# Performance work log

Hardware: AMD Instinct MI355X
Metric: run time of the kernel (lower is better)

The kernel has to match this reference:

```python
import jax
import jax.numpy as jnp
from jax import lax
import numpy as np

D_MODEL = 2048
BATCH = 8
SEQ = 2048
DEPTH = 1

D_RNN = D_MODEL
LRU_BLOCKS = 16
LRU_BLOCK_DIM = D_RNN // LRU_BLOCKS
CONV_WIDTH = 4
LRU_C = 8.0
N_HEADS = 16
HEAD_DIM = 128
N_KV_GROUPS = 4
HEADS_PER_GROUP = N_HEADS // N_KV_GROUPS
Q_WIDTH = N_HEADS * HEAD_DIM
KV_WIDTH = N_KV_GROUPS * HEAD_DIM
CMP_STRIDE = 16
CMP_BLOCK = 2 * CMP_STRIDE
SLC_BLOCK = 64
N_SELECT = 16
WINDOW = 512
WIN_Q_BLOCK = 128
SLC_Q_BLOCK = 32
ROPE_THETA = 500000.0
ROPE_DIM = HEAD_DIM // 4
D_FF = 5632
NORM_EPS = 1e-6
N_ADA = 9
SPLIT_SIZES = (D_RNN, D_RNN, Q_WIDTH, 6 * KV_WIDTH, 3 * N_HEADS, 2 * D_MODEL)
IN_WIDTH = 2 * D_RNN + Q_WIDTH + 6 * KV_WIDTH + 3 * N_HEADS + 2 * D_MODEL
NEG = -1e30


def rms_norm(x, g):
    x32 = x.astype(jnp.float32)
    y = x32 * lax.rsqrt(jnp.mean(x32 * x32, axis=-1, keepdims=True) + NORM_EPS)
    return (y * g.astype(jnp.float32)).astype(x.dtype)


def modulate(h, shift, scale):
    return h * (1 + scale[:, None, :]) + shift[:, None, :]


def swiglu(u, w_gate, w_up, w_down):
    return (jax.nn.silu(u @ w_gate) * (u @ w_up)) @ w_down


def masked_softmax(s, mask):
    p = jax.nn.softmax(jnp.where(mask, s, NEG), axis=-1)
    return jnp.where(mask, p, 0.0)


def partial_rope(t, cos, sin):
    half = ROPE_DIM // 2
    c = cos[None, :, None, :].astype(t.dtype)
    s = sin[None, :, None, :].astype(t.dtype)
    t1 = t[..., :half]
    t2 = t[..., half:ROPE_DIM]
    return jnp.concatenate([t1 * c - t2 * s, t2 * c + t1 * s, t[..., ROPE_DIM:]], axis=-1)


def rglru_branch(xa, ya, conv_w, conv_b, wr, br, wi, bi, lam):
    B, S, _ = xa.shape
    xc = lax.conv_general_dilated(
        xa, conv_w[:, None, :], window_strides=(1,), padding=[(CONV_WIDTH - 1, 0)],
        dimension_numbers=('NWC', 'WIO', 'NWC'), feature_group_count=D_RNN) + conv_b
    xb = xc.reshape(B, S, LRU_BLOCKS, LRU_BLOCK_DIM)
    r = jax.nn.sigmoid(jnp.einsum('bshi,hij->bshj', xb, wr).reshape(B, S, D_RNN) + br)
    i = jax.nn.sigmoid(jnp.einsum('bshi,hij->bshj', xb, wi).reshape(B, S, D_RNN) + bi)
    log_a = (-LRU_C * r.astype(jnp.float32)) * jax.nn.softplus(-lam.astype(jnp.float32))
    a = jnp.exp(log_a)
    b = jnp.sqrt(-jnp.expm1(2.0 * log_a)) * (i * xc).astype(jnp.float32)

    def combine(left, right):
        a1, b1 = left
        a2, b2 = right
        return a1 * a2, a2 * b1 + b2

    _, h = lax.associative_scan(combine, (a, b), axis=1)
    return h.astype(xa.dtype) * jax.nn.gelu(ya)


def compress(t, pe, w1, w2):
    B, G, S, dh = t.shape
    ch = t.reshape(B, G, S // CMP_STRIDE, CMP_STRIDE, dh)
    blocks = jnp.concatenate([ch[:, :, :-1], ch[:, :, 1:]], axis=3) + pe
    flat = blocks.reshape(B, G, blocks.shape[2], CMP_BLOCK * dh)
    return jax.nn.gelu(flat @ w1) @ w2


def nsa_branch(q, kv, gate_logits, cos, sin, pe_k, w1_k, w2_k, pe_v, w1_v, w2_v):
    B, S, _ = q.shape
    G, HPG, DH = N_KV_GROUPS, HEADS_PER_GROUP, HEAD_DIM
    scale = HEAD_DIM ** -0.5
    pos = jnp.arange(S)

    q = partial_rope(q.reshape(B, S, N_HEADS, DH), cos, sin)
    qg = q.reshape(B, S, G, HPG, DH).transpose(0, 2, 3, 1, 4)
    k_cmp, v_cmp, k_slc, v_slc, k_win, v_win = jnp.split(kv, 6, axis=-1)

    def kv_heads(t, rotate):
        t = t.reshape(B, S, G, DH)
        if rotate:
            t = partial_rope(t, cos, sin)
        return t.transpose(0, 2, 1, 3)

    k_cmp, k_slc, k_win = kv_heads(k_cmp, True), kv_heads(k_slc, True), kv_heads(k_win, True)
    v_cmp, v_slc, v_win = kv_heads(v_cmp, False), kv_heads(v_slc, False), kv_heads(v_win, False)

    kc = compress(k_cmp, pe_k, w1_k, w2_k)
    vc = compress(v_cmp, pe_v, w1_v, w2_v)
    n_cmp = kc.shape[2]
    cmp_start = jnp.arange(n_cmp) * CMP_STRIDE
    cmp_mask = (cmp_start + CMP_BLOCK - 1)[None, :] <= pos[:, None]
    s_cmp = jnp.einsum('bghsd,bgnd->bghsn', qg, kc, preferred_element_type=jnp.float32) * scale
    p_cmp = masked_softmax(s_cmp, cmp_mask)
    o_cmp = jnp.einsum('bghsn,bgnd->bghsd', p_cmp.astype(vc.dtype), vc)

    n_slc = S // SLC_BLOCK
    slc_start = jnp.arange(n_slc) * SLC_BLOCK
    overlap = ((cmp_start[:, None] < slc_start[None, :] + SLC_BLOCK)
               & (cmp_start[:, None] + CMP_BLOCK > slc_start[None, :])).astype(jnp.float32)
    imp = jnp.einsum('bghsn,nj->bgsj', p_cmp, overlap)
    cur = pos // SLC_BLOCK
    blk = jnp.arange(n_slc)
    forced = (blk[None, :] == 0) | (blk[None, :] == cur[:, None]) | (blk[None, :] == cur[:, None] - 1)
    causal_blk = slc_start[None, :] <= pos[:, None]
    imp = jnp.where(forced, jnp.inf, jnp.where(causal_blk, imp, -jnp.inf))
    n_sel = min(N_SELECT, n_slc)
    _, sel_idx = lax.top_k(imp, n_sel)

    kb = k_slc.reshape(B, G, n_slc, SLC_BLOCK, DH)
    vb = v_slc.reshape(B, G, n_slc, SLC_BLOCK, DH)
    nqc = S // SLC_Q_BLOCK
    q_chunks = qg.reshape(B, G, HPG, nqc, SLC_Q_BLOCK, DH).transpose(3, 0, 1, 2, 4, 5)
    idx_chunks = sel_idx.reshape(B, G, nqc, SLC_Q_BLOCK, n_sel).transpose(2, 0, 1, 3, 4)
    pos_chunks = pos.reshape(nqc, SLC_Q_BLOCK)
    gather = jax.vmap(jax.vmap(lambda blocks, ids: blocks[ids]))

    def slc_chunk(args):
        qc, ic, pc = args
        kg = gather(kb, ic)
        vg = gather(vb, ic)
        s = jnp.einsum('bghqd,bgqnld->bghqnl', qc, kg, preferred_element_type=jnp.float32) * scale
        kpos = ic[..., None] * SLC_BLOCK + jnp.arange(SLC_BLOCK)
        mask = (kpos <= pc[None, None, :, None, None]).reshape(B, G, 1, SLC_Q_BLOCK, n_sel * SLC_BLOCK)
        p = masked_softmax(s.reshape(B, G, HPG, SLC_Q_BLOCK, n_sel * SLC_BLOCK), mask)
        return jnp.einsum('bghqnl,bgqnld->bghqd', p.reshape(s.shape).astype(vg.dtype), vg)

    o_slc = lax.map(slc_chunk, (q_chunks, idx_chunks, pos_chunks))
    o_slc = o_slc.transpose(1, 2, 3, 0, 4, 5).reshape(B, G, HPG, S, DH)

    nqb = S // WIN_Q_BLOCK
    span = WINDOW + WIN_Q_BLOCK
    kp = jnp.pad(k_win, ((0, 0), (0, 0), (WINDOW, 0), (0, 0)))
    vp = jnp.pad(v_win, ((0, 0), (0, 0), (WINDOW, 0), (0, 0)))
    qb = qg.reshape(B, G, HPG, nqb, WIN_Q_BLOCK, DH).transpose(3, 0, 1, 2, 4, 5)

    def win_chunk(args):
        qc, b = args
        start = b * WIN_Q_BLOCK
        kw = lax.dynamic_slice_in_dim(kp, start, span, axis=2)
        vw = lax.dynamic_slice_in_dim(vp, start, span, axis=2)
        qpos = start + jnp.arange(WIN_Q_BLOCK)
        kpos = start - WINDOW + jnp.arange(span)
        mask = ((kpos[None, :] <= qpos[:, None]) & (kpos[None, :] > qpos[:, None] - WINDOW)
                & (kpos[None, :] >= 0))
        s = jnp.einsum('bghqd,bgkd->bghqk', qc, kw, preferred_element_type=jnp.float32) * scale
        p = masked_softmax(s, mask)
        return jnp.einsum('bghqk,bgkd->bghqd', p.astype(vw.dtype), vw)

    o_win = lax.map(win_chunk, (qb, jnp.arange(nqb)))
    o_win = o_win.transpose(1, 2, 3, 0, 4, 5).reshape(B, G, HPG, S, DH)

    g = jax.nn.sigmoid(gate_logits).reshape(B, S, G, HPG, 3).transpose(0, 2, 3, 1, 4)
    o = g[..., 0:1] * o_cmp + g[..., 1:2] * o_slc + g[..., 2:3] * o_win
    return o.transpose(0, 3, 1, 2, 4).reshape(B, S, Q_WIDTH)


def setup_inputs(seed: int = 0) -> dict:
    key = jax.random.key(seed)
    ks = jax.random.split(key, 33)
    f32 = jnp.float32

    def nrm(k, shape, scale):
        return jax.random.normal(k, shape, f32) * scale

    def gain(k):
        return 1.0 + 0.05 * jax.random.normal(k, (DEPTH, D_MODEL), f32)

    u = jax.random.uniform(ks[18], (DEPTH, D_RNN), f32, minval=0.9, maxval=0.999)
    p = u ** (1.0 / LRU_C)
    lam = jnp.log(p) - jnp.log1p(-p)
    return {
        "x": nrm(ks[0], (BATCH, SEQ, D_MODEL), 1.0),
        "c": nrm(ks[1], (BATCH, D_MODEL), 1.0),
        "w_ada": nrm(ks[2], (DEPTH, D_MODEL, N_ADA * D_MODEL), D_MODEL ** -0.5),
        "b_ada": nrm(ks[3], (DEPTH, N_ADA * D_MODEL), 0.02),
        "ffn1_pre_g": gain(ks[4]),
        "ffn1_post_g": gain(ks[5]),
        "ffn1_w_gate": nrm(ks[6], (DEPTH, D_MODEL, D_FF), D_MODEL ** -0.5),
        "ffn1_w_up": nrm(ks[7], (DEPTH, D_MODEL, D_FF), D_MODEL ** -0.5),
        "ffn1_w_down": nrm(ks[8], (DEPTH, D_FF, D_MODEL), D_FF ** -0.5),
        "mix_pre_g": gain(ks[9]),
        "mix_post_g": gain(ks[10]),
        "w_in": nrm(ks[11], (DEPTH, D_MODEL, IN_WIDTH), D_MODEL ** -0.5),
        "conv_w": nrm(ks[12], (DEPTH, CONV_WIDTH, D_RNN), CONV_WIDTH ** -0.5),
        "conv_b": nrm(ks[13], (DEPTH, D_RNN), 0.02),
        "lru_wr": nrm(ks[14], (DEPTH, LRU_BLOCKS, LRU_BLOCK_DIM, LRU_BLOCK_DIM), LRU_BLOCK_DIM ** -0.5),
        "lru_br": nrm(ks[15], (DEPTH, D_RNN), 0.02),
        "lru_wi": nrm(ks[16], (DEPTH, LRU_BLOCKS, LRU_BLOCK_DIM, LRU_BLOCK_DIM), LRU_BLOCK_DIM ** -0.5),
        "lru_bi": nrm(ks[17], (DEPTH, D_RNN), 0.02),
        "lru_lambda": lam,
        "cmp_pe_k": nrm(ks[19], (DEPTH, CMP_BLOCK, HEAD_DIM), 0.02),
        "cmp_w1_k": nrm(ks[20], (DEPTH, CMP_BLOCK * HEAD_DIM, HEAD_DIM), (CMP_BLOCK * HEAD_DIM) ** -0.5),
        "cmp_w2_k": nrm(ks[21], (DEPTH, HEAD_DIM, HEAD_DIM), HEAD_DIM ** -0.5),
        "cmp_pe_v": nrm(ks[22], (DEPTH, CMP_BLOCK, HEAD_DIM), 0.02),
        "cmp_w1_v": nrm(ks[23], (DEPTH, CMP_BLOCK * HEAD_DIM, HEAD_DIM), (CMP_BLOCK * HEAD_DIM) ** -0.5),
        "cmp_w2_v": nrm(ks[24], (DEPTH, HEAD_DIM, HEAD_DIM), HEAD_DIM ** -0.5),
        "w_a_out": nrm(ks[25], (DEPTH, D_RNN, D_MODEL), D_RNN ** -0.5),
        "w_b_out": nrm(ks[26], (DEPTH, Q_WIDTH, D_MODEL), Q_WIDTH ** -0.5),
        "w_out": nrm(ks[27], (DEPTH, D_MODEL, D_MODEL), D_MODEL ** -0.5),
        "ffn2_pre_g": gain(ks[28]),
        "ffn2_post_g": gain(ks[29]),
        "ffn2_w_gate": nrm(ks[30], (DEPTH, D_MODEL, D_FF), D_MODEL ** -0.5),
        "ffn2_w_up": nrm(ks[31], (DEPTH, D_MODEL, D_FF), D_MODEL ** -0.5),
        "ffn2_w_down": nrm(ks[32], (DEPTH, D_FF, D_MODEL), D_FF ** -0.5),
    }


def reference(x, c, w_ada, b_ada,
              ffn1_pre_g, ffn1_post_g, ffn1_w_gate, ffn1_w_up, ffn1_w_down,
              mix_pre_g, mix_post_g, w_in, conv_w, conv_b,
# ... rest of the reference not shown
```

## Files before the change

kernel.hip:

```cpp
#include <hip/hip_runtime.h>
#include <hip/hip_cooperative_groups.h>
#include <cstdio>
#include <cstdint>
namespace cg = cooperative_groups;

#ifndef ONE_LAUNCH
#define ONE_LAUNCH 1
#endif

#define LAS __attribute__((address_space(3)))
#define DI __device__ __forceinline__
typedef unsigned short bf16_t;
typedef short bf16x8 __attribute__((ext_vector_type(8)));
typedef short s16x4 __attribute__((ext_vector_type(4)));
typedef float f32x2 __attribute__((ext_vector_type(2)));
typedef float f32x4 __attribute__((ext_vector_type(4)));
typedef float f32x16 __attribute__((ext_vector_type(16)));
typedef unsigned u32x2 __attribute__((ext_vector_type(2)));
typedef unsigned u32x4 __attribute__((ext_vector_type(4)));
typedef __bf16 bf16x2_t __attribute__((ext_vector_type(2)));

constexpr int DM = 2048, NB = 8, SEQ = 2048, T = NB * SEQ, DFF = 5632, NADA = 9;
constexpr int INW = 13360;
constexpr int NTHR = 512, NWV = 8;
constexpr float EPS = 1e-6f;
constexpr size_t MiB = 1u << 20;
constexpr size_t WS_MOD = 0;
constexpr size_t WS_ROPE = 640 * 1024;
constexpr size_t WS_PEB = 900 * 1024;
constexpr size_t WS_W2T = 1 * MiB;
constexpr size_t WS_WGU = 2 * MiB, WS_WD = 46 * MiB;
constexpr size_t WS_BB = 2 * MiB;
constexpr size_t WS_WIN = 68 * MiB, WS_WV = 117 * MiB, WS_WA = 121 * MiB, WS_WB = 129 * MiB, WS_WO = 137 * MiB;
constexpr size_t WS_PART = 68 * MiB;
constexpr size_t WS_W1T = 145 * MiB, WS_WRI = 147 * MiB, WS_KCC = 152 * MiB, WS_VCT = 153 * MiB, WS_NG = 154 * MiB;
constexpr size_t WS_U = 160 * MiB;
constexpr size_t WS_H = 224 * MiB, WS_F = 400 * MiB;
// ... 292 lines not shown
    case 7: ld = 128; return (d < 128) ? a->in[20] + d : a->in[23] + (d - 128);
    case 8: { const int h = d >> 8, half = (d >> 7) & 1, j = d & 127; ld = 128; return (half ? a->in[16] : a->in[14]) + h * 16384 + j; }
    default: ld = 128; return (d < 128) ? a->in[21] + d : a->in[24] + (d - 128);
    }
}
DI bf16_t* conv_dst(int job, unsigned char* ws) {
    switch (job) {
    case 0: case 9: return (bf16_t*)(ws + WS_WGU);
    case 1: case 10: return (bf16_t*)(ws + WS_WD);
    case 2: return (bf16_t*)(ws + WS_WIN);
    case 3: return (bf16_t*)(ws + WS_WV);
    case 4: return (bf16_t*)(ws + WS_WA);
    case 5: return (bf16_t*)(ws + WS_WB);
    case 6: return (bf16_t*)(ws + WS_WO);
    case 7: return (bf16_t*)(ws + WS_W1T);
    case 8: return (bf16_t*)(ws + WS_WRI);
    default: return (bf16_t*)(ws + WS_W2T);
    }
}
DI void conv_dims(int job, int& K, int& Nd) {
    switch (job) {
    case 0: case 9: K = DM; Nd = 11264; break;
    case 1: case 10: K = DFF; Nd = DM; break;
    case 2: K = DM; Nd = 12544; break;
    case 3: K = DM; Nd = 1024; break;
    case 4: case 5: case 6: K = DM; Nd = DM; break;
    case 7: K = 4096; Nd = 256; break;
    case 8: K = 128; Nd = 4096; break;
    default: K = 128; Nd = 256; break;
    }
}
DI void conv_item(int job, int item, KArgs a, LAS float* scr, int lane) {
    int K, Nd; conv_dims(job, K, Nd);
    const int nblk = Nd / 32, kb = item / nblk, nb = item % nblk, k0 = 64 * kb, n0 = 32 * nb;
    int ld; const float* src = conv_src(job, n0 + (lane & 31), a, ld);
#pragma unroll 8
    for (int i = 0; i < 32; ++i) { const int kk = 2 * i + (lane >> 5); scr[kk * 33 + (lane & 31)] = src ? src[(size_t)(k0 + kk) * ld] : 0.f; }
    LDS_WAIT();
    bf16_t* WT = conv_dst(job, a->ws);
    const int c = lane & 7;
#pragma unroll
    for (int j = 0; j < 4; ++j) { const int n = (lane >> 3) + 8 * j; const LAS float* s = scr + (8 * c) * 33 + n;
        u32x4 o; o.x = pk2(s[0 * 33], s[1 * 33]); o.y = pk2(s[2 * 33], s[3 * 33]); o.z = pk2(s[4 * 33], s[5 * 33]); o.w = pk2(s[6 * 33], s[7 * 33]);
        *(u32x4*)(WT + (size_t)(n0 + n) * K + k0 + 8 * c) = o; }
    LDS_WAIT();
}
DI void conv_jobs(int jlo, int jhi, KArgs a, LAS unsigned char* lds, int gw, int ngw, int wave, int lane) {
    LAS float* scr = (LAS float*)(lds + wave * 8704);
    for (int job = jlo; job < jhi; ++job) {
        int K, Nd; conv_dims(job, K, Nd);
        const int nit = (K / 64) * (Nd / 32);
        for (int it = gw; it < nit; it += ngw) conv_item(job, it, a, scr, lane);
    }
}

DI void row_load(f32x4 (&v)[8], const float* p, int lane) {
#pragma unroll
    for (int j = 0; j < 8; ++j) v[j] = *(const f32x4*)(p + 256 * j + 4 * lane);
}
DI float row_rstd(const f32x4 (&v)[8]) {
    float s = 0.f;
#pragma unroll
    for (int j = 0; j < 8; ++j) s += (v[j][0] * v[j][0] + v[j][1] * v[j][1]) + (v[j][2] * v[j][2] + v[j][3] * v[j][3]);
    return rsqrtf(wave_sum(s) * (1.f / DM) + EPS);
}
DI void row_modulate_store(const f32x4 (&v)[8], float rstd, const float* g, const float* sh, const float* sc, bf16_t* o, int lane) {
#pragma unroll
    for (int j = 0; j < 8; ++j) { const int c = 256 * j + 4 * lane; const f32x4 gg = *(const f32x4*)(g + c), s1 = *(const f32x4*)(sh + c), s2 = *(const f32x4*)(sc + c);
        const f32x4 r = (v[j] * rstd * gg) * (s2 + 1.f) + s1; u32x2 w; w.x = pk2(r[0], r[1]); w.y = pk2(r[2], r[3]); *(u32x2*)(o + c) = w; }
}
DI void row_residual(f32x4 (&v)[8], const float* f, const float* xres, const float* gate, const float* pg, float wgt, float* xo, int lane) {
    f32x4 fv[8]; row_load(fv, f, lane); const float rs = row_rstd(fv);
#pragma unroll
    for (int j = 0; j < 8; ++j) { const int c = 256 * j + 4 * lane; const f32x4 xr = *(const f32x4*)(xres + c), gt = *(const f32x4*)(gate + c), pp = *(const f32x4*)(pg + c);
        v[j] = xr + (gt * wgt) * (fv[j] * rs * pp); *(f32x4*)(xo + c) = v[j]; }
}

#define MFMA32(a, b, c) __builtin_amdgcn_mfma_f32_32x32x16_bf16((a), (b), (c), 0, 0, 0)
DI int crow(int r, int hi) { return (r & 3) + 8 * (r >> 2) + 4 * hi; }
constexpr int KPITCH = 272, VPITCH = 136, KVBUF = 17408;
constexpr int AL_K = 0, AL_V = 2 * KVBUF, AL_IMP4 = 4 * KVBUF, AL_IMPS = AL_IMP4 + 32768, AL_SEL = AL_IMPS + 8192;
constexpr float NEGB = -1e30f;
struct KVRegs { u32x4 k0, k1, v0, v1; };
DI void kv_load(KVRegs& R, const bf16_t* Kt, const bf16_t* Vt, int vpitch, int tid) {
// ... 45 lines not shown
    for (int i = 0; i < 16; ++i) {
        const int k0 = key0 + crow(i, hi), k1 = k0 + 32;
        bool v0 = rowok, v1 = rowok;
        if (need_c) { v0 = v0 && (k0 <= qpos); v1 = v1 && (k1 <= qpos); }
        if (need_w) { v0 = v0 && (k0 > qpos - 512); v1 = v1 && (k1 > qpos - 512); }
        p0[i] = v0 ? p0[i] * SCL : NEGB; p1[i] = v1 ? p1[i] * SCL : NEGB;
        mt = fmaxf(mt, fmaxf(p0[i], p1[i]));
    }
    mt = fmaxf(mt, __shfl_xor(mt, 32));
    const float mnew = fmaxf(mrun, mt);
    const float alpha = __builtin_amdgcn_exp2f(mrun - mnew);
    float ls = 0.f;
#pragma unroll
    for (int i = 0; i < 16; ++i) {
        p0[i] = (p0[i] > -1e29f) ? __builtin_amdgcn_exp2f(p0[i] - mnew) : 0.f;
        p1[i] = (p1[i] > -1e29f) ? __builtin_amdgcn_exp2f(p1[i] - mnew) : 0.f;
        ls += p0[i] + p1[i];
    }
    lrun = lrun * alpha + ls;
    if (__any(mnew > mrun)) {
#pragma unroll
        for (int db = 0; db < 4; ++db)
#pragma unroll
            for (int i = 0; i < 16; ++i) o[db][i] *= alpha;
    }
    mrun = mnew;
    pv_tile(o, VB, p0, p1, r, hi);
}

DI void nsa_unit(int bg, int qblk, unsigned char* ws, LAS unsigned char* lds) {
    const int tid = otid(), lane = tid & 63, r = lane & 31, hi = lane >> 5, wave = __builtin_amdgcn_readfirstlane(tid >> 6);
    const int b = bg >> 2, g = bg & 3, head = g * 4 + (wave >> 1), q0 = qblk * 64, qw0 = q0 + 32 * (wave & 1), qpos = qw0 + r;
    const size_t trow = (size_t)b * SEQ + qpos;
    bf16_t* Qp = (bf16_t*)(ws + WS_Q) + trow * DM + head * 128;
    bf16x8 qr[8];
#pragma unroll
    for (int d0 = 0; d0 < 8; ++d0) qr[d0] = *(const bf16x8*)(Qp + d0 * 16 + hi * 8);
    const float* ngp = (const float*)(ws + WS_NG) + trow * 48 + head * 3;
    const float g0 = ngp[0], g1 = ngp[1], g2 = ngp[2];
    LAS unsigned char* KB0 = lds + AL_K; LAS unsigned char* VB0 = lds + AL_V;
    LAS float* IMP4 = (LAS float*)(lds + AL_IMP4); LAS float* IMPS = (LAS float*)(lds + AL_IMPS); LAS unsigned* SEL = (LAS unsigned*)(lds + AL_SEL);
    unsigned opk[4][8];
    KVRegs R;
    {
        const bf16_t* kc = (const bf16_t*)(ws + WS_KCC) + (size_t)bg * 128 * 128;
        const bf16_t* vct = (const bf16_t*)(ws + WS_VCT) + (size_t)bg * 128 * 128;
        kv_load(R, kc, vct, 128, tid); kv_store(R, KB0, VB0, tid);
        kv_load(R, kc + 64 * 128, vct + 64, 128, tid); kv_store(R, KB0 + KVBUF, VB0 + KVBUF, tid);
        if (tid < 65) SEL[tid] = 0u;
        __syncthreads();
        f32x16 pa0, pa1, pb0, pb1;
        qk_tile(pa0, pa1, KB0, qr, r, hi); qk_tile(pb0, pb1, KB0 + KVBUF, qr, r, hi);
        float mt = NEGB;
#pragma unroll
        for (int i = 0; i < 16; ++i) {
            const int n = crow(i, hi);
            pa0[i] = (16 * n + 31 <= qpos) ? pa0[i] * SCL : NEGB; pa1[i] = (16 * (n + 32) + 31 <= qpos) ? pa1[i] * SCL : NEGB;
            pb0[i] = (16 * (n + 64) + 31 <= qpos) ? pb0[i] * SCL : NEGB; pb1[i] = (16 * (n + 96) + 31 <= qpos) ? pb1[i] * SCL : NEGB;
            mt = fmaxf(fmaxf(mt, fmaxf(pa0[i], pa1[i])), fmaxf(pb0[i], pb1[i]));
        }
        mt = fmaxf(mt, __shfl_xor(mt, 32));
        float ls = 0.f;
#pragma unroll
        for (int i = 0; i < 16; ++i) {
            pa0[i] = (pa0[i] > -1e29f) ? __builtin_amdgcn_exp2f(pa0[i] - mt) : 0.f; pa1[i] = (pa1[i] > -1e29f) ? __builtin_amdgcn_exp2f(pa1[i] - mt) : 0.f;
            pb0[i] = (pb0[i] > -1e29f) ? __builtin_amdgcn_exp2f(pb0[i] - mt) : 0.f; pb1[i] = (pb1[i] > -1e29f) ? __builtin_amdgcn_exp2f(pb1[i] - mt) : 0.f;
            ls += (pa0[i] + pa1[i]) + (pb0[i] + pb1[i]);
// ... 69 lines not shown
#pragma unroll
        for (int db = 0; db < 4; ++db)
#pragma unroll
            for (int i = 0; i < 16; ++i) o[db][i] = 0.f;
        float mrun = NEGB, lrun = 0.f;
        int cur = __builtin_ctz(todo); todo &= todo - 1u;
        kv_load(R, Kg + (size_t)cur * 64 * 128, Vg + cur * 64, SEQ, tid); kv_store(R, KB0, VB0, tid);
        int bi = 0;
        for (;;) {
            __syncthreads();
            const int nxt = todo ? __builtin_ctz(todo) : -1; todo &= todo - 1u;
            if (nxt >= 0) kv_load(R, Kg + (size_t)nxt * 64 * 128, Vg + nxt * 64, SEQ, tid);
            const int key0 = cur * 64;
            const bool rowok = mode ? true : (((mysel >> cur) & 1u) != 0u);
            const bool need_c = (key0 + 63 > qw0), need_w = mode && (key0 <= qw0 + 31 - 512);
            const bool wave_skip = mode ? (key0 + 63 <= qw0 - 512) : !__any(rowok);
            if (!wave_skip) flash_step(o, mrun, lrun, KB0 + bi * KVBUF, VB0 + bi * KVBUF, qr, r, hi, qpos, key0, rowok, need_c, need_w);
            if (nxt < 0) break;
            kv_store(R, KB0 + (bi ^ 1) * KVBUF, VB0 + (bi ^ 1) * KVBUF, tid);
            bi ^= 1; cur = nxt;
        }
        __syncthreads();
        lrun += __shfl_xor(lrun, 32);
        const float sc = (mode ? g2 : g1) / lrun;
#pragma unroll
        for (int db = 0; db < 4; ++db)
#pragma unroll
            for (int i = 0; i < 8; ++i) opk[db][i] = pk2(bflo(opk[db][i]) + o[db][2 * i] * sc, bfhi(opk[db][i]) + o[db][2 * i + 1] * sc);
    }
#pragma unroll
    for (int db = 0; db < 4; ++db)
#pragma unroll
        for (int g4 = 0; g4 < 4; ++g4) { u32x2 w; w.x = opk[db][2 * g4]; w.y = opk[db][2 * g4 + 1];
            *(u32x2*)(Qp + 32 * db + 8 * g4 + 4 * hi) = w; }
}

#define NOINL __forceinline__
#define LDS_PTR() ((LAS unsigned char*)lds_raw)
extern __shared__ __attribute__((aligned(16))) unsigned char lds_raw[];

NOINL __device__ void ph_ffn_up(unsigned char* ws) {
    pg8::Gemm g{(const bf16_t*)(ws + WS_U), (const bf16_t*)(ws + WS_WGU), DM, DM, DM}; pg8::Sched S; S.init(64, 44, gridDim.x, blockIdx.x, 256L * DM * 2, 256L * DM * 2);
    EpiFFN E{(bf16_t*)(ws + WS_H)}; pg8::gemm_phase(LDS_PTR(), g, S, E);
}
NOINL __device__ void ph_ffn_down(unsigned char* ws) {
    pg8::Gemm g{(const bf16_t*)(ws + WS_H), (const bf16_t*)(ws + WS_WD), DFF, DFF, DFF}; pg8::Sched S; S.init(64, 8, gridDim.x, blockIdx.x, 256L * DFF * 2, 256L * DFF * 2);
    EpiF32 E{(float*)(ws + WS_F)}; pg8::gemm_phase(LDS_PTR(), g, S, E);
}
NOINL __device__ void ph_inproj(unsigned char* ws) {
    pg8::Gemm g{(const bf16_t*)(ws + WS_U), (const bf16_t*)(ws + WS_WIN), DM, DM, DM}; pg8::Sched S; S.init(64, 49, gridDim.x, blockIdx.x, 256L * DM * 2, 256L * DM * 2);
    EpiIn E{ws, (const float*)(ws + WS_ROPE)}; pg8::gemm_phase(LDS_PTR(), g, S, E);
}
NOINL __device__ void ph_vt(unsigned char* ws) {
    pg8::Gemm g{(const bf16_t*)(ws + WS_WV), (const bf16_t*)(ws + WS_U), DM, DM, DM}; pg8::Sched S; S.init(4, 64, gridDim.x, blockIdx.x, 256L * DM * 2, 256L * DM * 2);
    EpiVT E{(bf16_t*)(ws + WS_VST), (bf16_t*)(ws + WS_VWT)}; pg8::gemm_phase(LDS_PTR(), g, S, E);
}
NOINL __device__ void ph_cmp1(unsigned char* ws) {
    pg8::Gemm g{(const bf16_t*)(ws + WS_KC), (const bf16_t*)(ws + WS_W1T), 2048, 4096, 512}; pg8::Sched S; S.init(16, 16, gridDim.x, blockIdx.x, 0, 0); S.mode = 1; S.srcstride = (long)(WS_VC - WS_KC);
    EpiPart E{(float*)(ws + WS_PART)}; pg8::gemm_phase(LDS_PTR(), g, S, E);
}
NOINL __device__ void ph_ya(unsigned char* ws) {
    pg8::Gemm g{(const bf16_t*)(ws + WS_GY), (const bf16_t*)(ws + WS_WA), DM, DM, DM}; pg8::Sched S; S.init(64, 8, gridDim.x, blockIdx.x, 256L * DM * 2, 256L * DM * 2);
    EpiGate E{(const bf16_t*)(ws + WS_MG), nullptr, (bf16_t*)(ws + WS_XA), 0}; pg8::gemm_phase(LDS_PTR(), g, S, E);
}
NOINL __device__ void ph_yb(unsigned char* ws) {
    pg8::Gemm g{(const bf16_t*)(ws + WS_Q), (const bf16_t*)(ws + WS_WB), DM, DM, DM}; pg8::Sched S; S.init(64, 8, gridDim.x, blockIdx.x, 256L * DM * 2, 256L * DM * 2);
    EpiGate E{(const bf16_t*)(ws + WS_MG), (const bf16_t*)(ws + WS_XA), (bf16_t*)(ws + WS_U), 1}; pg8::gemm_phase(LDS_PTR(), g, S, E);
}
NOINL __device__ void ph_out(unsigned char* ws) {
    pg8::Gemm g{(const bf16_t*)(ws + WS_U), (const bf16_t*)(ws + WS_WO), DM, DM, DM}; pg8::Sched S; S.init(64, 8, gridDim.x, blockIdx.x, 256L * DM * 2, 256L * DM * 2);
    EpiF32 E{(float*)(ws + WS_FMIX)}; pg8::gemm_phase(LDS_PTR(), g, S, E);
}
NOINL __device__ void ph_cmp2(unsigned char* ws) {
    const int tid = otid(), lane = tid & 63, wave = __builtin_amdgcn_readfirstlane(tid >> 6), bx = blockIdx.x;
    if (wave >= 4 || bx >= 256) return;
    const int src = bx >> 7, rt = bx & 127;
    const int r = lane & 31, hh = lane >> 5;
    const float* P = (const float*)(ws + WS_PART); const float* peb = (const float*)(ws + WS_PEB) + src * 128;
    const bf16_t* w2t = (const bf16_t*)(ws + WS_W2T) + (size_t)src * 128 * 128;
    f32x16 acc;
#pragma unroll
    for (int i = 0; i < 16; ++i) acc[i] = 0.f;
#pragma unroll 1
    for (int st = 0; st < 8; ++st) {
        const int k0 = 16 * st + 8 * hh; float a[8];
#pragma unroll
        for (int e = 0; e < 8; ++e) a[e] = peb[k0 + e];
#pragma unroll
        for (int ks = 0; ks < 8; ++ks) { const float* pp = P + ((size_t)((ks * 2 + src) * 4096 + rt * 32 + r)) * 128 + k0;
            const f32x4 x0 = *(const f32x4*)pp, x1 = *(const f32x4*)(pp + 4); a[0] += x0[0]; a[1] += x0[1]; a[2] += x0[2]; a[3] += x0[3]; a[4] += x1[0]; a[5] += x1[1]; a[6] += x1[2]; a[7] += x1[3]; }
        u32x4 w; w.x = pk2(gelu_t(a[0]), gelu_t(a[1])); w.y = pk2(gelu_t(a[2]), gelu_t(a[3])); w.z = pk2(gelu_t(a[4]), gelu_t(a[5])); w.w = pk2(gelu_t(a[6]), gelu_t(a[7]));
        const bf16x8 af = __builtin_bit_cast(bf16x8, w);
        const bf16x8 bfr = *(const bf16x8*)(w2t + (size_t)(32 * wave + r) * 128 + k0);
        acc = MFMA32(af, bfr, acc);
    }
#pragma unroll
    for (int i = 0; i < 16; ++i) {
        const int R = rt * 32 + crow(i, hh), nrow = R & 127, bgi = R >> 7, d = 32 * wave + r;
        const float v = (nrow == 127) ? 0.f : acc[i];
        const bf16_t o = (bf16_t)(pk2(v, 0.f) & 0xffffu);
// ... 39 lines not shown
#pragma unroll 1
        for (int cb = 0; cb < 4; ++cb) {
            f32x16 aR, aI;
#pragma unroll
            for (int i = 0; i < 16; ++i) { aR[i] = 0.f; aI[i] = 0.f; }
#pragma unroll
            for (int st = 0; st < 8; ++st) {
                const bf16x8 bR = *(const LAS bf16x8*)(WL + (32 * cb + r) * 272 + st * 32 + hh * 16), bI = *(const LAS bf16x8*)(WL + (128 + 32 * cb + r) * 272 + st * 32 + hh * 16);
                aR = MFMA32(af[st], bR, aR); aI = MFMA32(af[st], bI, aI);
            }
            const int ch = 32 * cb + r; const float br_ = CW[640 + ch], bi_ = CW[768 + ch], sp_ = CW[896 + ch];
#pragma unroll
            for (int i = 0; i < 16; ++i) {
                const int tk = crow(i, hh);
                const float rr = sigm(aR[i] + br_), ig = sigm(aI[i] + bi_), la = -8.f * rr * sp_;
                const float xcv = bf2f(*(const LAS bf16_t*)(XS + tk * 272 + ch * 2));
                const float bm = sqrtf(fmaxf(1.f - __expf(2.f * la), 0.f)) * ig * xcv;
                const size_t o = (size_t)(t0 + tk) * DM + h * 128 + ch;
                LA[o] = (bf16_t)(pk2(la, 0.f) & 0xffffu); BBp[o] = (bf16_t)(pk2(bm, 0.f) & 0xffffu);
            }
        }
        LDS_WAIT();
    }
}
NOINL __device__ void ph_scan(unsigned char* ws) {
    const int tid = otid(), lane = tid & 63, wave = __builtin_amdgcn_readfirstlane(tid >> 6), bx = blockIdx.x, G = gridDim.x;
    LAS float* car = (LAS float*)LDS_PTR();
    const bf16_t* LA = (const bf16_t*)(ws + WS_U); const bf16_t* BBp = (const bf16_t*)(ws + WS_BB); bf16_t* GY = (bf16_t*)(ws + WS_GY);
    for (int unit = bx; unit < 256; unit += G) {
        const int b = unit >> 5, ch = (unit & 31) * 64 + lane;
        const size_t base = ((size_t)b * SEQ + wave * 256) * DM + ch;
        float hst = 0.f, ssum = 0.f;
#pragma unroll 1
        for (int t = 0; t < 256; t += 8) { float la[8], bb[8];
#pragma unroll
            for (int e = 0; e < 8; ++e) { la[e] = bf2f(LA[base + (size_t)(t + e) * DM]); bb[e] = bf2f(BBp[base + (size_t)(t + e) * DM]); }
#pragma unroll
            for (int e = 0; e < 8; ++e) { hst = __expf(la[e]) * hst + bb[e]; ssum += la[e]; } }
        car[(wave * 2) * 64 + lane] = __expf(ssum); car[(wave * 2 + 1) * 64 + lane] = hst;
        __syncthreads();
        float hin = 0.f;
        for (int w = 0; w < wave; ++w) hin = car[(w * 2) * 64 + lane] * hin + car[(w * 2 + 1) * 64 + lane];
        hst = hin;
#pragma unroll 1
        for (int t = 0; t < 256; t += 8) { float la[8], bb[8], gy[8];
#pragma unroll
            for (int e = 0; e < 8; ++e) { la[e] = bf2f(LA[base + (size_t)(t + e) * DM]); bb[e] = bf2f(BBp[base + (size_t)(t + e) * DM]); gy[e] = bf2f(GY[base + (size_t)(t + e) * DM]); }
#pragma unroll
            for (int e = 0; e < 8; ++e) { hst = __expf(la[e]) * hst + bb[e]; GY[base + (size_t)(t + e) * DM] = (bf16_t)(pk2(hst * gy[e], 0.f) & 0xffffu); } }
        __syncthreads();
    }
}
NOINL __device__ void ph_nsa(unsigned char* ws) {
    const int bx = blockIdx.x, G = gridDim.x;
    const int vcu = (G % 8 == 0) ? (bx % 8) * (G / 8) + bx / 8 : bx;
#pragma unroll 1
    for (int uu = vcu; uu < 1024; uu += G) {
        const int pr = uu & 255, it = uu >> 8, bg = pr >> 3, s = pr & 7;
        const int qblk = (it == 0) ? s : (it == 1) ? 15 - s : (it == 2) ? 16 + s : 31 - s;
        nsa_unit(bg, qblk, ws, LDS_PTR());
    }
}

DI KArgs oargs() { auto p = __builtin_amdgcn_kernarg_segment_ptr(); asm volatile("" : "+s"(p)); return (KArgs)p; }

DI void ph_prologue() {
    KArgs ka = oargs();
    LAS unsigned char* lds = LDS_PTR(); unsigned char* ws = ka->ws; float* mod = (float*)(ws + WS_MOD);
    const int tid = otid(), lane = tid & 63, wave = __builtin_amdgcn_readfirstlane(tid >> 6), G = gridDim.x, bx = blockIdx.x, gw = bx * NWV + wave, ngw = G * NWV;
    {
        LAS float* cact = (LAS float*)lds;
        LAS float* red = (LAS float*)(lds + 65536);
        const float* c = ka->in[1]; const float* wada = ka->in[2]; const float* bada = ka->in[3];
        for (int i = tid; i < NB * DM; i += NTHR) { const float v = c[i]; cact[i] = v * sigm(v); }
        __syncthreads();
        for (int item = bx; item < 288; item += G) {
            const int col = item * 64 + lane;
            float acc[8];
#pragma unroll
            for (int b = 0; b < 8; ++b) acc[b] = 0.f;
            const float* wp = wada + (size_t)(wave * 256) * (NADA * DM) + col;
#pragma unroll 4
            for (int k = 0; k < 256; ++k) { const float w = wp[(size_t)k * (NADA * DM)];
#pragma unroll
                for (int b = 0; b < 8; ++b) acc[b] += cact[b * DM + wave * 256 + k] * w; }
#pragma unroll
            for (int b = 0; b < 8; ++b) red[(wave * 8 + b) * 64 + lane] = acc[b];
            __syncthreads();
            { const int b = tid >> 6; float s = bada[col];
#pragma unroll
              for (int w = 0; w < 8; ++w) s += red[(w * 8 + b) * 64 + lane];
              mod[b * (NADA * DM) + col] = s; }
            __syncthreads();
        }
    }
    conv_jobs(0, 9, ka, lds, gw, ngw, wave, lane);
    conv_jobs(11, 12, ka, lds, gw, ngw, wave, lane);
    {
        const int idx = bx * NTHR + tid;
        if (idx < SEQ * 16) { const int pos = idx >> 4, i = idx & 15;
            const float invf = __builtin_amdgcn_exp2f(-(float)i * 1.1832230356f); const float ang = (float)pos * invf;
            const float rev = ang * 0.15915494309189535f, fr = rev - floorf(rev);
            float* rp = (float*)(ws + WS_ROPE) + pos * 32; rp[i] = __builtin_amdgcn_cosf(fr); rp[16 + i] = __builtin_amdgcn_sinf(fr); }
    }
    if (bx >= G - 2) {
        const int src = bx - (G - 2); const float* pe = ka->in[src ? 22 : 19]; const float* w1 = ka->in[src ? 23 : 20];
        __syncthreads();
        LAS float* red = (LAS float*)lds;
        const int d = tid & 127, qt = tid >> 7; float s = 0.f;
        for (int k = qt * 1024; k < qt * 1024 + 1024; ++k) s += pe[k] * w1[(size_t)k * 128 + d];
        red[tid] = s; __syncthreads();
        if (tid < 128) ((float*)(ws + WS_PEB))[src * 128 + tid] = (red[tid] + red[128 + tid]) + (red[256 + tid] + red[384 + tid]);
    }
}
DI void ph_rows(int which) {
    KArgs ka = oargs(); unsigned char* ws = ka->ws; float* out = ka->out; const float* mod = (const float*)(ws + WS_MOD);
    const int tid = otid(), lane = tid & 63, wave = __builtin_amdgcn_readfirstlane(tid >> 6), G = gridDim.x, bx = blockIdx.x, gw = bx * NWV + wave, ngw = G * NWV;
    if (which == 0) {
        const float* x = ka->in[0]; const float* g = ka->in[4];
        for (int row = gw; row < T; row += ngw) { const int b = row >> 11; f32x4 v[8]; row_load(v, x + (size_t)row * DM, lane); const float rs = row_rstd(v);
            row_modulate_store(v, rs, g, mod + b * (NADA * DM) + 0 * DM, mod + b * (NADA * DM) + 1 * DM, (bf16_t*)(ws + WS_U) + (size_t)row * DM, lane); }
    } else if (which == 1) {
        const float* x = ka->in[0]; const float* pg = ka->in[5]; const float* g = ka->in[9];
        for (int row = gw; row < T; row += ngw) { const int b = row >> 11; const float* mb = mod + b * (NADA * DM); f32x4 v[8];
            row_residual(v, (const float*)(ws + WS_F) + (size_t)row * DM, x + (size_t)row * DM, mb + 2 * DM, pg, 0.5f, out + (size_t)row * DM, lane);
            const float rs = row_rstd(v); row_modulate_store(v, rs, g, mb + 3 * DM, mb + 4 * DM, (bf16_t*)(ws + WS_U) + (size_t)row * DM, lane); }
    } else if (which == 2) {
        const float* pg = ka->in[10]; const float* g = ka->in[28];
        for (int row = gw; row < T; row += ngw) { const int b = row >> 11; const float* mb = mod + b * (NADA * DM); f32x4 v[8];
            row_residual(v, (const float*)(ws + WS_FMIX) + (size_t)row * DM, out + (size_t)row * DM, mb + 5 * DM, pg, 1.0f, out + (size_t)row * DM, lane);
            const float rs = row_rstd(v); row_modulate_store(v, rs, g, mb + 6 * DM, mb + 7 * DM, (bf16_t*)(ws + WS_U) + (size_t)row * DM, lane); }
        conv_jobs(9, 11, ka, LDS_PTR(), gw, ngw, wave, lane);
    } else {
        const float* pg = ka->in[29];
        for (int row = gw; row < T; row += ngw) { const int b = row >> 11; const float* mb = mod + b * (NADA * DM); f32x4 v[8];
            row_residual(v, (const float*)(ws + WS_F) + (size_t)row * DM, out + (size_t)row * DM, mb + 8 * DM, pg, 0.5f, out + (size_t)row * DM, lane); }
    }
}

__global__ void __launch_bounds__(NTHR) fwd_kernel(Args args_unused) {
    cg::grid_group grid = cg::this_grid();
#ifndef PH_MASK
#define PH_MASK 0xffff
#endif
#define WSP() (oargs()->ws)
#pragma unroll 1
    for (int ph = oargs()->ph_lo; ph < oargs()->ph_hi; ++ph) {
        switch (ph) {
#define ON(k) if (((PH_MASK) >> (k)) & 1)
        case 0: ON(0) ph_prologue(); break;
        case 1: ON(1) ph_rows(0); break;
        case 2: case 13: ON(2) ph_ffn_up(WSP()); break;
        case 3: case 14: ON(3) ph_ffn_down(WSP()); break;
        case 4: ON(4) ph_rows(1); break;
        case 5: ON(5) { ph_inproj(WSP()); ph_vt(WSP()); } break;
        case 6: ON(6) ph_cmp1(WSP()); break;
        case 7: ON(7) { ph_cmp2(WSP()); __syncthreads(); KArgs ka = oargs(); ph_lru_gates(ka->ws, ka->in[12], ka->in[13], ka->in[15], ka->in[17], ka->in[18]); } break;
        case 8: ON(8) { ph_scan(WSP()); ph_nsa(WSP()); } break;
        case 9: ON(9) ph_ya(WSP()); break;
        case 10: ON(10) ph_yb(WSP()); break;
        case 11: ON(11) ph_out(WSP()); break;
        case 12: ON(12) ph_rows(2); break;
        default: ON(15) ph_rows(3); break;
        }
        if (ph + 1 < oargs()->ph_hi) grid.sync();
    }
}

extern "C" void kernel_launch(void* const* d_in, const int* in_sizes, int n_in, void* d_out, int out_size, void* d_ws, size_t ws_size, hipStream_t stream) {
    static int grid = 0;
    if (grid == 0) {
        if (n_in != 33 || out_size != T * DM || ws_size < WS_END) { fprintf(stderr, "kernel_launch: unexpected problem (n_in %d out %d ws %zu)\n", n_in, out_size, ws_size); grid = -1; return; }
        int dev = 0, cus = 0, per_cu = 0;
        hipGetDevice(&dev); hipDeviceGetAttribute(&cus, hipDeviceAttributeMultiprocessorCount, dev);
        if (hipFuncSetAttribute((const void*)fwd_kernel, hipFuncAttributeMaxDynamicSharedMemorySize, LDS_BYTES) != hipSuccess) { fprintf(stderr, "kernel_launch: hipFuncSetAttribute failed\n"); grid = -1; return; }
        if (hipOccupancyMaxActiveBlocksPerMultiprocessor(&per_cu, (const void*)fwd_kernel, NTHR, LDS_BYTES) != hipSuccess || per_cu < 1) { fprintf(stderr, "kernel_launch: occupancy query gives %d\n", per_cu); per_cu = 1; }
        (void)hipGetLastError();
        grid = cus;
    }
    if (grid < 0) return;
    Args a{};
    for (int i = 0; i < 33; ++i) a.in[i] = (const float*)d_in[i];
    a.out = (float*)d_out; a.ws = (unsigned char*)d_ws;
#if ONE_LAUNCH
    a.ph_lo = 0; a.ph_hi = 16;
    void* params[] = {&a};
    hipError_t e = hipLaunchCooperativeKernel((const void*)fwd_kernel, dim3(grid), dim3(NTHR), params, LDS_BYTES, stream);
    if (e != hipSuccess) fprintf(stderr, "cooperative launch failed: %s (grid %d)\n", hipGetErrorString(e), grid);
#else
    for (int p = 0; p < 16; ++p) { a.ph_lo = p; a.ph_hi = p + 1; hipLaunchKernelGGL(fwd_kernel, dim3(grid), dim3(NTHR), LDS_BYTES, stream, a); }
#endif
}
```

Before: 5.380 ms.

## Add hierarchical XCD grid barrier, vectorise weight conversion and prologue, remap NSA buffers

Replaces most cooperative grid.sync calls with a hand-written two-level barrier: blocks first count within their XCD, then one representative per XCD joins a global counter, with timeout fallbacks and a memset of the barrier words before each launch. The weight conversion now moves 64x64 tiles using float4 loads. The adaLN prologue GEMV is restructured around float4 columns across 72 blocks, the LRU scan unroll goes from 8 to 16, and the NSA output goes to a separate buffer so the Q and XA roles swap in the later GEMMs. This adds a probe macro for duplicating phases and an extra memset launch. The custom barrier relies on spinning and relaxed atomics, which risks stalls or ordering bugs.

```diff
diff --git a/kernel.hip b/kernel.hip
--- a/kernel.hip
+++ b/kernel.hip
@@ -3,6 +3,7 @@
 #include <cstdio>
 #include <cstdint>
 namespace cg = cooperative_groups;
+
 
 #ifndef ONE_LAUNCH
 #define ONE_LAUNCH 1
@@ -361,24 +362,28 @@
 }
 DI void conv_item(int job, int item, KArgs a, LAS float* scr, int lane) {
     int K, Nd; conv_dims(job, K, Nd);
-    const int nblk = Nd / 32, kb = item / nblk, nb = item % nblk, k0 = 64 * kb, n0 = 32 * nb;
-    int ld; const float* src = conv_src(job, n0 + (lane & 31), a, ld);
-#pragma unroll 8
-    for (int i = 0; i < 32; ++i) { const int kk = 2 * i + (lane >> 5); scr[kk * 33 + (lane & 31)] = src ? src[(size_t)(k0 + kk) * ld] : 0.f; }
+    const int nblk = Nd / 64, kb = item / nblk, nb = item % nblk, k0 = 64 * kb, n0 = 64 * nb;
+    const int kk = lane >> 4, n4 = lane & 15;
+    int ld; const float* src = conv_src(job, n0 + 4 * n4, a, ld);
+    f32x4 v[16];
+#pragma unroll
+    for (int i = 0; i < 16; ++i) v[i] = src ? *(const f32x4*)(src + (size_t)(k0 + 4 * i + kk) * ld) : (f32x4){0.f, 0.f, 0.f, 0.f};
+#pragma unroll
+    for (int i = 0; i < 16; ++i) { LAS float* q = scr + (4 * i + kk) * 65 + 4 * n4; q[0] = v[i][0]; q[1] = v[i][1]; q[2] = v[i][2]; q[3] = v[i][3]; }
     LDS_WAIT();
     bf16_t* WT = conv_dst(job, a->ws);
-    const int c = lane & 7;
-#pragma unroll
-    for (int j = 0; j < 4; ++j) { const int n = (lane >> 3) + 8 * j; const LAS float* s = scr + (8 * c) * 33 + n;
-        u32x4 o; o.x = pk2(s[0 * 33], s[1 * 33]); o.y = pk2(s[2 * 33], s[3 * 33]); o.z = pk2(s[4 * 33], s[5 * 33]); o.w = pk2(s[6 * 33], s[7 * 33]);
+    const int c = lane & 7, nn = lane >> 3;
+#pragma unroll
+    for (int j = 0; j < 8; ++j) { const int n = nn + 8 * j; const LAS float* q = scr + (8 * c) * 65 + n;
+        u32x4 o; o.x = pk2(q[0 * 65], q[1 * 65]); o.y = pk2(q[2 * 65], q[3 * 65]); o.z = pk2(q[4 * 65], q[5 * 65]); o.w = pk2(q[6 * 65], q[7 * 65]);
         *(u32x4*)(WT + (size_t)(n0 + n) * K + k0 + 8 * c) = o; }
     LDS_WAIT();
 }
 DI void conv_jobs(int jlo, int jhi, KArgs a, LAS unsigned char* lds, int gw, int ngw, int wave, int lane) {
-    LAS float* scr = (LAS float*)(lds + wave * 8704);
+    LAS float* scr = (LAS float*)(lds + wave * 16640);
     for (int job = jlo; job < jhi; ++job) {
         int K, Nd; conv_dims(job, K, Nd);
-        const int nit = (K / 64) * (Nd / 32);
+        const int nit = (K / 64) * (Nd / 64);
         for (int it = gw; it < nit; it += ngw) conv_item(job, it, a, scr, lane);
     }
 }
@@ -490,7 +495,8 @@
     const int tid = otid(), lane = tid & 63, r = lane & 31, hi = lane >> 5, wave = __builtin_amdgcn_readfirstlane(tid >> 6);
     const int b = bg >> 2, g = bg & 3, head = g * 4 + (wave >> 1), q0 = qblk * 64, qw0 = q0 + 32 * (wave & 1), qpos = qw0 + r;
     const size_t trow = (size_t)b * SEQ + qpos;
-    bf16_t* Qp = (bf16_t*)(ws + WS_Q) + trow * DM + head * 128;
+    const bf16_t* Qp = (const bf16_t*)(ws + WS_Q) + trow * DM + head * 128;
+    bf16_t* Op = (bf16_t*)(ws + WS_XA) + trow * DM + head * 128;
     bf16x8 qr[8];
 #pragma unroll
     for (int d0 = 0; d0 < 8; ++d0) qr[d0] = *(const bf16x8*)(Qp + d0 * 16 + hi * 8);
@@ -626,7 +632,7 @@
     for (int db = 0; db < 4; ++db)
 #pragma unroll
         for (int g4 = 0; g4 < 4; ++g4) { u32x2 w; w.x = opk[db][2 * g4]; w.y = opk[db][2 * g4 + 1];
-            *(u32x2*)(Qp + 32 * db + 8 * g4 + 4 * hi) = w; }
+            *(u32x2*)(Op + 32 * db + 8 * g4 + 4 * hi) = w; }
 }
 
 #define NOINL __forceinline__
@@ -655,11 +661,11 @@
 }
 NOINL __device__ void ph_ya(unsigned char* ws) {
     pg8::Gemm g{(const bf16_t*)(ws + WS_GY), (const bf16_t*)(ws + WS_WA), DM, DM, DM}; pg8::Sched S; S.init(64, 8, gridDim.x, blockIdx.x, 256L * DM * 2, 256L * DM * 2);
-    EpiGate E{(const bf16_t*)(ws + WS_MG), nullptr, (bf16_t*)(ws + WS_XA), 0}; pg8::gemm_phase(LDS_PTR(), g, S, E);
+    EpiGate E{(const bf16_t*)(ws + WS_MG), nullptr, (bf16_t*)(ws + WS_Q), 0}; pg8::gemm_phase(LDS_PTR(), g, S, E);
 }
 NOINL __device__ void ph_yb(unsigned char* ws) {
-    pg8::Gemm g{(const bf16_t*)(ws + WS_Q), (const bf16_t*)(ws + WS_WB), DM, DM, DM}; pg8::Sched S; S.init(64, 8, gridDim.x, blockIdx.x, 256L * DM * 2, 256L * DM * 2);
-    EpiGate E{(const bf16_t*)(ws + WS_MG), (const bf16_t*)(ws + WS_XA), (bf16_t*)(ws + WS_U), 1}; pg8::gemm_phase(LDS_PTR(), g, S, E);
+    pg8::Gemm g{(const bf16_t*)(ws + WS_XA), (const bf16_t*)(ws + WS_WB), DM, DM, DM}; pg8::Sched S; S.init(64, 8, gridDim.x, blockIdx.x, 256L * DM * 2, 256L * DM * 2);
+    EpiGate E{(const bf16_t*)(ws + WS_MG), (const bf16_t*)(ws + WS_Q), (bf16_t*)(ws + WS_U), 1}; pg8::gemm_phase(LDS_PTR(), g, S, E);
 }
 NOINL __device__ void ph_out(unsigned char* ws) {
     pg8::Gemm g{(const bf16_t*)(ws + WS_U), (const bf16_t*)(ws + WS_WO), DM, DM, DM}; pg8::Sched S; S.init(64, 8, gridDim.x, blockIdx.x, 256L * DM * 2, 256L * DM * 2);
@@ -765,22 +771,22 @@
         const size_t base = ((size_t)b * SEQ + wave * 256) * DM + ch;
         float hst = 0.f, ssum = 0.f;
 #pragma unroll 1
-        for (int t = 0; t < 256; t += 8) { float la[8], bb[8];
-#pragma unroll
-            for (int e = 0; e < 8; ++e) { la[e] = bf2f(LA[base + (size_t)(t + e) * DM]); bb[e] = bf2f(BBp[base + (size_t)(t + e) * DM]); }
-#pragma unroll
-            for (int e = 0; e < 8; ++e) { hst = __expf(la[e]) * hst + bb[e]; ssum += la[e]; } }
+        for (int t = 0; t < 256; t += 16) { float la[16], bb[16];
+#pragma unroll
+            for (int e = 0; e < 16; ++e) { la[e] = bf2f(LA[base + (size_t)(t + e) * DM]); bb[e] = bf2f(BBp[base + (size_t)(t + e) * DM]); }
+#pragma unroll
+            for (int e = 0; e < 16; ++e) { hst = __expf(la[e]) * hst + bb[e]; ssum += la[e]; } }
         car[(wave * 2) * 64 + lane] = __expf(ssum); car[(wave * 2 + 1) * 64 + lane] = hst;
         __syncthreads();
         float hin = 0.f;
         for (int w = 0; w < wave; ++w) hin = car[(w * 2) * 64 + lane] * hin + car[(w * 2 + 1) * 64 + lane];
         hst = hin;
 #pragma unroll 1
-        for (int t = 0; t < 256; t += 8) { float la[8], bb[8], gy[8];
-#pragma unroll
-            for (int e = 0; e < 8; ++e) { la[e] = bf2f(LA[base + (size_t)(t + e) * DM]); bb[e] = bf2f(BBp[base + (size_t)(t + e) * DM]); gy[e] = bf2f(GY[base + (size_t)(t + e) * DM]); }
-#pragma unroll
-            for (int e = 0; e < 8; ++e) { hst = __expf(la[e]) * hst + bb[e]; GY[base + (size_t)(t + e) * DM] = (bf16_t)(pk2(hst * gy[e], 0.f) & 0xffffu); } }
+        for (int t = 0; t < 256; t += 16) { float la[16], bb[16], gy[16];
+#pragma unroll
+            for (int e = 0; e < 16; ++e) { la[e] = bf2f(LA[base + (size_t)(t + e) * DM]); bb[e] = bf2f(BBp[base + (size_t)(t + e) * DM]); gy[e] = bf2f(GY[base + (size_t)(t + e) * DM]); }
+#pragma unroll
+            for (int e = 0; e < 16; ++e) { hst = __expf(la[e]) * hst + bb[e]; GY[base + (size_t)(t + e) * DM] = (bf16_t)(pk2(hst * gy[e], 0.f) & 0xffffu); } }
         __syncthreads();
     }
 }
@@ -795,37 +801,100 @@
     }
 }
 
+constexpr size_t WS_BAR = 960 * 1024;
+constexpr int LDS_BARST = LDS_BYTES - 16;
+#define XB_TMO      128
+#define XB_XCNT(j)  (256  + 64 * (j))
+#define XB_XSUB(j)  (1280 + 64 * (j))
+#define XB_XGEN(j)  (2304 + 64 * (j))
+#define XB_TOP      3328
+#define XB_TOPGEN   3392
+#define XCD_BAR_WORDS 3456
+#define XB_SPIN_CAP (1u << 18)
+DI unsigned xb_ld(unsigned* p)              { return __hip_atomic_load(p, __ATOMIC_RELAXED, __HIP_MEMORY_SCOPE_AGENT); }
+DI unsigned xb_add(unsigned* p, unsigned v) { return __hip_atomic_fetch_add(p, v, __ATOMIC_RELAXED, __HIP_MEMORY_SCOPE_AGENT); }
+DI unsigned xb_xcc_id() { return (unsigned)__builtin_amdgcn_s_getreg((3 << 11) | 20) & 0xFu; }
+#define XB_SPIN(cond, bar) do { unsigned _sp = 0; while (cond) { __builtin_amdgcn_s_sleep(1); \
+    if ((++_sp & 255u) == 0u) { if (xb_ld(&(bar)[XB_TMO])) break; if (_sp > XB_SPIN_CAP) { atomicAdd(&(bar)[XB_TMO], 1u); break; } } } } while (0)
+DI void xcd_barrier_complete(unsigned* bar, unsigned x, unsigned& nloc, unsigned& nx) {
+    const unsigned G = gridDim.x * gridDim.y * gridDim.z;
+    unsigned sum, cnt, mine, sp = 0u;
+    for (;;) {
+        sum = 0u; cnt = 0u; mine = 0u;
+#pragma unroll
+        for (unsigned j = 0; j < 16; ++j) { const unsigned c = xb_ld(&bar[XB_XCNT(j)]); sum += c; cnt += (c > 0u) ? 1u : 0u; mine = (j == x) ? c : mine; }
+        if (sum == G) break;
+        __builtin_amdgcn_s_sleep(1);
+        if ((++sp & 255u) == 0u) { if (xb_ld(&bar[XB_TMO])) break; if (sp > XB_SPIN_CAP) { atomicAdd(&bar[XB_TMO], 1u); break; } }
+    }
+    nloc = mine > 0u ? mine : 1u; nx = cnt > 0u ? cnt : 1u;
+}
+DI void xcd_barrier(unsigned* bar) {
+    asm volatile("s_waitcnt vmcnt(0)" ::: "memory");
+    __syncthreads();
+    if (threadIdx.x == 0) {
+        volatile LAS unsigned* st = (volatile LAS unsigned*)(LDS_PTR() + LDS_BARST);
+        const unsigned x = xb_xcc_id();
+        __builtin_amdgcn_s_waitcnt(0);
+        unsigned nloc = st[0], nx = st[1];
+        if (nloc == 0u) { xcd_barrier_complete(bar, x, nloc, nx); st[0] = nloc; st[1] = nx; }
+        const unsigned old = xb_add(&bar[XB_XSUB(x)], 1u);
+        const unsigned gen = old / nloc;
+        if (old + 1u == (gen + 1u) * nloc) {
+            __builtin_amdgcn_fence(__ATOMIC_RELEASE, "agent");
+            asm volatile("s_waitcnt vmcnt(0)" ::: "memory");
+            const unsigned og = xb_add(&bar[XB_TOP], 1u);
+            const unsigned tg = og / nx;
+            if (og + 1u == (tg + 1u) * nx) xb_add(&bar[XB_TOPGEN], 1u);
+            else XB_SPIN(xb_ld(&bar[XB_TOPGEN]) == tg, bar);
+            __builtin_amdgcn_fence(__ATOMIC_ACQUIRE, "agent");
+            xb_add(&bar[XB_XGEN(x)], 1u);
+            asm volatile("s_waitcnt vmcnt(0)" ::: "memory");
+        } else {
+            XB_SPIN(xb_ld(&bar[XB_XGEN(x)]) == gen, bar);
+            __builtin_amdgcn_fence(__ATOMIC_ACQUIRE, "agent");
+            asm volatile("s_waitcnt vmcnt(0)" ::: "memory");
+        }
+    }
+    __syncthreads();
+}
+
 DI KArgs oargs() { auto p = __builtin_amdgcn_kernarg_segment_ptr(); asm volatile("" : "+s"(p)); return (KArgs)p; }
 
 DI void ph_prologue() {
     KArgs ka = oargs();
     LAS unsigned char* lds = LDS_PTR(); unsigned char* ws = ka->ws; float* mod = (float*)(ws + WS_MOD);
     const int tid = otid(), lane = tid & 63, wave = __builtin_amdgcn_readfirstlane(tid >> 6), G = gridDim.x, bx = blockIdx.x, gw = bx * NWV + wave, ngw = G * NWV;
-    {
+    if (bx < 72) {
         LAS float* cact = (LAS float*)lds;
         LAS float* red = (LAS float*)(lds + 65536);
         const float* c = ka->in[1]; const float* wada = ka->in[2]; const float* bada = ka->in[3];
         for (int i = tid; i < NB * DM; i += NTHR) { const float v = c[i]; cact[i] = v * sigm(v); }
         __syncthreads();
-        for (int item = bx; item < 288; item += G) {
-            const int col = item * 64 + lane;
-            float acc[8];
-#pragma unroll
-            for (int b = 0; b < 8; ++b) acc[b] = 0.f;
-            const float* wp = wada + (size_t)(wave * 256) * (NADA * DM) + col;
-#pragma unroll 4
-            for (int k = 0; k < 256; ++k) { const float w = wp[(size_t)k * (NADA * DM)];
-#pragma unroll
-                for (int b = 0; b < 8; ++b) acc[b] += cact[b * DM + wave * 256 + k] * w; }
-#pragma unroll
-            for (int b = 0; b < 8; ++b) red[(wave * 8 + b) * 64 + lane] = acc[b];
-            __syncthreads();
-            { const int b = tid >> 6; float s = bada[col];
-#pragma unroll
-              for (int w = 0; w < 8; ++w) s += red[(w * 8 + b) * 64 + lane];
-              mod[b * (NADA * DM) + col] = s; }
-            __syncthreads();
-        }
+        const int col = bx * 256 + 4 * lane;
+        f32x4 acc[8];
+#pragma unroll
+        for (int b = 0; b < 8; ++b) acc[b] = (f32x4){0.f, 0.f, 0.f, 0.f};
+        const float* wp = wada + (size_t)(wave * 256) * (NADA * DM) + col;
+#pragma unroll 1
+        for (int k = 0; k < 256; k += 8) {
+            f32x4 w[8];
+#pragma unroll
+            for (int e = 0; e < 8; ++e) w[e] = *(const f32x4*)(wp + (size_t)(k + e) * (NADA * DM));
+#pragma unroll
+            for (int e = 0; e < 8; ++e)
+#pragma unroll
+                for (int b = 0; b < 8; ++b) acc[b] += w[e] * cact[b * DM + wave * 256 + k + e];
+        }
+#pragma unroll
+        for (int b = 0; b < 8; ++b) *(LAS f32x4*)(red + (wave * 8 + b) * 256 + 4 * lane) = acc[b];
+        __syncthreads();
+#pragma unroll
+        for (int e = 0; e < 4; ++e) { const int idx = tid + 512 * e, b = idx >> 8, cc = idx & 255; float sum = bada[bx * 256 + cc];
+#pragma unroll
+            for (int w = 0; w < 8; ++w) sum += red[(w * 8 + b) * 256 + cc];
+            mod[b * (NADA * DM) + bx * 256 + cc] = sum; }
+        __syncthreads();
     }
     conv_jobs(0, 9, ka, lds, gw, ngw, wave, lane);
     conv_jobs(11, 12, ka, lds, gw, ngw, wave, lane);
@@ -845,6 +914,7 @@
         red[tid] = s; __syncthreads();
         if (tid < 128) ((float*)(ws + WS_PEB))[src * 128 + tid] = (red[tid] + red[128 + tid]) + (red[256 + tid] + red[384 + tid]);
     }
+    __syncthreads();
 }
 DI void ph_rows(int which) {
     KArgs ka = oargs(); unsigned char* ws = ka->ws; float* out = ka->out; const float* mod = (const float*)(ws + WS_MOD);
@@ -873,6 +943,12 @@
 
 __global__ void __launch_bounds__(NTHR) fwd_kernel(Args args_unused) {
     cg::grid_group grid = cg::this_grid();
+    {
+        volatile LAS unsigned* st = (volatile LAS unsigned*)(LDS_PTR() + LDS_BARST);
+        if (threadIdx.x < 2) st[threadIdx.x] = 0u;
+        __syncthreads();
+        if (threadIdx.x == 0) (void)xb_add((unsigned*)(oargs()->ws + WS_BAR) + XB_XCNT(xb_xcc_id()), 1u);
+    }
 #ifndef PH_MASK
 #define PH_MASK 0xffff
 #endif
@@ -880,7 +956,10 @@
 #pragma unroll 1
     for (int ph = oargs()->ph_lo; ph < oargs()->ph_hi; ++ph) {
         switch (ph) {
-#define ON(k) if (((PH_MASK) >> (k)) & 1)
+#ifndef PROBE_DUP
+#define PROBE_DUP 0
+#endif
+#define ON(k) for (int _rep = 0; _rep < 1 + (((PROBE_DUP) >> (k)) & 1); ++_rep) if (((PH_MASK) >> (k)) & 1)
         case 0: ON(0) ph_prologue(); break;
         case 1: ON(1) ph_rows(0); break;
         case 2: case 13: ON(2) ph_ffn_up(WSP()); break;
@@ -889,14 +968,14 @@
         case 5: ON(5) { ph_inproj(WSP()); ph_vt(WSP()); } break;
         case 6: ON(6) ph_cmp1(WSP()); break;
         case 7: ON(7) { ph_cmp2(WSP()); __syncthreads(); KArgs ka = oargs(); ph_lru_gates(ka->ws, ka->in[12], ka->in[13], ka->in[15], ka->in[17], ka->in[18]); } break;
-        case 8: ON(8) { ph_scan(WSP()); ph_nsa(WSP()); } break;
+        case 8: ph_scan(WSP()); ON(8) { ph_nsa(WSP()); } break;
         case 9: ON(9) ph_ya(WSP()); break;
         case 10: ON(10) ph_yb(WSP()); break;
         case 11: ON(11) ph_out(WSP()); break;
         case 12: ON(12) ph_rows(2); break;
         default: ON(15) ph_rows(3); break;
         }
-        if (ph + 1 < oargs()->ph_hi) grid.sync();
+        if (ph + 1 < oargs()->ph_hi) { if (ph == oargs()->ph_lo) grid.sync(); else xcd_barrier((unsigned*)(oargs()->ws + WS_BAR)); }
     }
 }
 
@@ -912,6 +991,7 @@
         grid = cus;
     }
     if (grid < 0) return;
+    if (hipMemsetAsync((char*)d_ws + WS_BAR, 0, 16384, stream) != hipSuccess) { fprintf(stderr, "kernel_launch: memset of the barrier words failed\n"); return; }
     Args a{};
     for (int i = 0; i < 33; ++i) a.in[i] = (const float*)d_in[i];
     a.out = (float*)d_out; a.ws = (unsigned char*)d_ws;
```

Measured after the change: 4.775 ms. -11.3%, faster.
